# Kernel optimization log

Measured on AMD Instinct MI355X. Metric: run time of the kernel, lower is better.

Reference implementation:

```python
"""Two-layer hybrid decoder trunk (causal).

Layer 0 (even): RMSNorm -> one combined projection partitioned into
  head group A: stick-breaking attention (8 heads x 64, no positional encoding, strictly causal)
  head group B: sliding-window (128) grouped-query attention (8 q heads / 2 kv heads x 64)
                with learned per-head sinks and the shared T5 relative-position bias
  -> concatenation of both groups -> one output projection -> residual add.
Layer 1 (odd): RMSNorm -> multi-head latent attention (DeepSeek-V3 style, low-rank q and kv,
  decoupled rotary key) -> residual add.
Every layer: RMSNorm -> SwiGLU FFN -> residual add. Final RMSNorm.

Inputs: x (BATCH, SEQ, D_MODEL) float32, positions (BATCH, SEQ) int32, weights.
Output: (BATCH, SEQ, D_MODEL).
"""
import math
import jax, jax.numpy as jnp
from jax import lax
import numpy as np

D_MODEL = 1024
BATCH = 4
SEQ = 4096
DEPTH = 2

BLOCK = 128
EPS = 1e-6
HEAD_DIM = 64
SB_HEADS = 8
SW_HEADS = 8
SW_KV_HEADS = 2
WINDOW = 128
SB_WIDTH = SB_HEADS * HEAD_DIM
SW_Q_WIDTH = SW_HEADS * HEAD_DIM
SW_KV_WIDTH = SW_KV_HEADS * HEAD_DIM
EVEN_SPLITS = [SB_WIDTH, SB_WIDTH, SB_WIDTH, SW_Q_WIDTH, SW_KV_WIDTH, SW_KV_WIDTH]
EVEN_IN_WIDTH = sum(EVEN_SPLITS)
EVEN_OUT_WIDTH = SB_WIDTH + SW_Q_WIDTH
REL_BUCKETS = 32
REL_MAX_DIST = 128
MLA_HEADS = 16
MLA_NOPE_DIM = 64
MLA_ROPE_DIM = 32
MLA_V_DIM = 64
MLA_Q_RANK = 384
MLA_KV_RANK = 256
MLA_DOWN_WIDTH = MLA_Q_RANK + MLA_KV_RANK + MLA_ROPE_DIM
ROPE_THETA = 10000.0
FFN_HIDDEN = -(-8 * D_MODEL // (3 * 256)) * 256
N_EVEN = (DEPTH + 1) // 2
N_ODD = DEPTH // 2


F32 = jnp.float32


def rmsnorm(x, g):
    xf = x.astype(F32)
    y = xf * lax.rsqrt(jnp.mean(xf * xf, axis=-1, keepdims=True) + EPS)
    return (y * g.astype(F32)).astype(x.dtype)


def t5_bucket(rel):
    max_exact = REL_BUCKETS // 2
    rel = jnp.maximum(rel, 0)
    relf = jnp.maximum(rel, 1).astype(F32)
    large = max_exact + (jnp.log(relf / max_exact) / math.log(REL_MAX_DIST / max_exact)
                         * (REL_BUCKETS - max_exact)).astype(jnp.int32)
    large = jnp.minimum(large, REL_BUCKETS - 1)
    return jnp.where(rel < max_exact, rel, large)


def stick_breaking_attention(q, k, v):
    B_, S, H, d = q.shape
    nb = S // BLOCK
    scale = d ** -0.5
    qb = q.reshape(B_, nb, BLOCK, H, d).transpose(1, 0, 3, 2, 4)
    key_pos = jnp.arange(S)

    def one_block(args):
        q_blk, i = args
        z = jnp.einsum('bhqd,bshd->bhqs', q_blk, k, preferred_element_type=F32) * scale
        q_pos = i * BLOCK + jnp.arange(BLOCK)
        causal = key_pos[None, :] < q_pos[:, None]
        log_beta = jax.nn.log_sigmoid(z)
        log_1m_beta = jnp.where(causal, jax.nn.log_sigmoid(-z), 0.0)
        between = lax.cumsum(log_1m_beta, axis=3, reverse=True) - log_1m_beta
        w = jnp.where(causal, jnp.exp(log_beta + between), 0.0)
        return jnp.einsum('bhqs,bshd->bqhd', w.astype(v.dtype), v)

    out = lax.map(one_block, (qb, jnp.arange(nb)))
    return out.transpose(1, 0, 2, 3, 4).reshape(B_, S, H * d)


def sliding_window_attention(q, k, v, sinks, rel_bias_table):
    B_, S, Hq, d = q.shape
    Hkv = k.shape[2]
    G = Hq // Hkv
    nb = S // BLOCK
    qb = q.reshape(B_, nb, BLOCK, Hkv, G, d)

    def banded(t):
        tb = t.reshape(B_, nb, BLOCK, Hkv, d)
        prev = jnp.concatenate([jnp.zeros_like(tb[:, :1]), tb[:, :-1]], axis=1)
        return jnp.concatenate([prev, tb], axis=2)

    kb, vb = banded(k), banded(v)
    logits = jnp.einsum('bnqkgd,bnskd->bnkgqs', qb, kb, preferred_element_type=F32) * d ** -0.5
    rel = BLOCK + jnp.arange(BLOCK)[:, None] - jnp.arange(2 * BLOCK)[None, :]
    in_window = (rel >= 0) & (rel < WINDOW)
    key_pos = (jnp.arange(nb)[:, None] - 1) * BLOCK + jnp.arange(2 * BLOCK)[None, :]
    valid = in_window[None] & (key_pos >= 0)[:, None, :]
    bias = rel_bias_table.astype(F32)[t5_bucket(rel)]
    bias = bias.transpose(2, 0, 1).reshape(Hkv, G, BLOCK, 2 * BLOCK)
    logits = jnp.where(valid[None, :, None, None], logits + bias, -jnp.inf)
    sink = sinks.astype(F32).reshape(Hkv, G)[:, :, None, None]
    m = jnp.maximum(jnp.max(logits, axis=-1, keepdims=True), sink)
    p = jnp.exp(logits - m)
    p = p / (jnp.sum(p, axis=-1, keepdims=True) + jnp.exp(sink - m))
    out = jnp.einsum('bnkgqs,bnskd->bnqkgd', p.astype(v.dtype), vb)
    return out.reshape(B_, S, Hq * d)


def rope(x, positions):
    half = x.shape[-1] // 2
    freqs = ROPE_THETA ** (-jnp.arange(half, dtype=F32) / half)
    ang = positions.astype(F32)[..., None] * freqs
    cos = jnp.cos(ang)[:, :, None, :]
    sin = jnp.sin(ang)[:, :, None, :]
    x1 = x[..., :half].astype(F32)
    x2 = x[..., half:].astype(F32)
    return jnp.concatenate([x1 * cos - x2 * sin, x2 * cos + x1 * sin], axis=-1).astype(x.dtype)


def mla_attention(q_nope, q_rope, k_nope, k_rope, v):
    B_, S, H, _ = q_nope.shape
    nb = S // BLOCK
    scale = (MLA_NOPE_DIM + MLA_ROPE_DIM) ** -0.5
    qn = q_nope.reshape(B_, nb, BLOCK, H, MLA_NOPE_DIM).transpose(1, 0, 2, 3, 4)
    qr = q_rope.reshape(B_, nb, BLOCK, H, MLA_ROPE_DIM).transpose(1, 0, 2, 3, 4)
    key_pos = jnp.arange(S)

    def one_block(args):
        qn_blk, qr_blk, i = args
        s = (jnp.einsum('bqhd,bshd->bhqs', qn_blk, k_nope, preferred_element_type=F32)
             + jnp.einsum('bqhr,bsr->bhqs', qr_blk, k_rope, preferred_element_type=F32)) * scale
        q_pos = i * BLOCK + jnp.arange(BLOCK)
        s = jnp.where(key_pos[None, :] <= q_pos[:, None], s, -jnp.inf)
        p = jax.nn.softmax(s, axis=-1)
        return jnp.einsum('bhqs,bshd->bqhd', p.astype(v.dtype), v)

    out = lax.map(one_block, (qn, qr, jnp.arange(nb)))
    return out.transpose(1, 0, 2, 3, 4).reshape(B_, S, H * MLA_V_DIM)


def even_mixer(h, w_in, sinks, rel_bias_table, w_out):
    B_, S, _ = h.shape
    proj = h @ w_in
    q_a, k_a, v_a, q_b, k_b, v_b = jnp.split(proj, list(np.cumsum(EVEN_SPLITS)[:-1]), axis=-1)
    hd = lambda t, n: t.reshape(B_, S, n, HEAD_DIM)
    o_a = stick_breaking_attention(hd(q_a, SB_HEADS), hd(k_a, SB_HEADS), hd(v_a, SB_HEADS))
    o_b = sliding_window_attention(hd(q_b, SW_HEADS), hd(k_b, SW_KV_HEADS), hd(v_b, SW_KV_HEADS),
                                   sinks, rel_bias_table)
    return jnp.concatenate([o_a, o_b], axis=-1) @ w_out


def mla_mixer(h, positions, w_down, q_norm, w_uq, kv_norm, w_ukv, w_o):
    B_, S, _ = h.shape
    down = h @ w_down
    c_q = down[..., :MLA_Q_RANK]
    c_kv = down[..., MLA_Q_RANK:MLA_Q_RANK + MLA_KV_RANK]
    k_rope = down[..., MLA_Q_RANK + MLA_KV_RANK:]
    q = (rmsnorm(c_q, q_norm) @ w_uq).reshape(B_, S, MLA_HEADS, MLA_NOPE_DIM + MLA_ROPE_DIM)
    q_nope = q[..., :MLA_NOPE_DIM]
    q_rope = rope(q[..., MLA_NOPE_DIM:], positions)
    kv = (rmsnorm(c_kv, kv_norm) @ w_ukv).reshape(B_, S, MLA_HEADS, MLA_NOPE_DIM + MLA_V_DIM)
    k_nope = kv[..., :MLA_NOPE_DIM]
    v = kv[..., MLA_NOPE_DIM:]
    k_rope = rope(k_rope[:, :, None, :], positions)[:, :, 0, :]
    return mla_attention(q_nope, q_rope, k_nope, k_rope, v) @ w_o


def swiglu(h, w_gate, w_up, w_down):
    return (jax.nn.silu(h @ w_gate) * (h @ w_up)) @ w_down


def setup_inputs(seed: int = 0) -> dict:
    key = jax.random.key(seed)
    ks = jax.random.split(key, 20)
    nrm = lambda k, shape, fan_in: jax.random.normal(k, shape, F32) * fan_in ** -0.5
    gain = lambda k, shape: 1.0 + 0.02 * jax.random.normal(k, shape, F32)
    x = jax.random.normal(ks[0], (BATCH, SEQ, D_MODEL), F32)
    offsets = jax.random.randint(ks[1], (BATCH, 1), 0, 1024, dtype=jnp.int32)
    positions = (jnp.arange(SEQ, dtype=jnp.int32)[None, :] + offsets).astype(jnp.int32)
    return {
        "x": x,
        "positions": positions,
        "attn_norm": gain(ks[2], (DEPTH, D_MODEL)),
        "ffn_norm": gain(ks[3], (DEPTH, D_MODEL)),
        "even_w_in": nrm(ks[4], (N_EVEN, D_MODEL, EVEN_IN_WIDTH), D_MODEL),
        "even_sinks": 0.5 * jax.random.normal(ks[5], (N_EVEN, SW_HEADS), F32),
        "even_w_out": nrm(ks[6], (N_EVEN, EVEN_OUT_WIDTH, D_MODEL), EVEN_OUT_WIDTH),
        "rel_bias_table": 0.5 * jax.random.normal(ks[7], (REL_BUCKETS, SW_HEADS), F32),
        "mla_w_down": nrm(ks[8], (N_ODD, D_MODEL, MLA_DOWN_WIDTH), D_MODEL),
        "mla_q_norm": gain(ks[9], (N_ODD, MLA_Q_RANK)),
        "mla_w_uq": nrm(ks[10], (N_ODD, MLA_Q_RANK, MLA_HEADS * (MLA_NOPE_DIM + MLA_ROPE_DIM)), MLA_Q_RANK),
        "mla_kv_norm": gain(ks[11], (N_ODD, MLA_KV_RANK)),
        "mla_w_ukv": nrm(ks[12], (N_ODD, MLA_KV_RANK, MLA_HEADS * (MLA_NOPE_DIM + MLA_V_DIM)), MLA_KV_RANK),
        "mla_w_o": nrm(ks[13], (N_ODD, MLA_HEADS * MLA_V_DIM, D_MODEL), MLA_HEADS * MLA_V_DIM),
        "ffn_w_gate": nrm(ks[14], (DEPTH, D_MODEL, FFN_HIDDEN), D_MODEL),
        "ffn_w_up": nrm(ks[15], (DEPTH, D_MODEL, FFN_HIDDEN), D_MODEL),
        "ffn_w_down": nrm(ks[16], (DEPTH, FFN_HIDDEN, D_MODEL), FFN_HIDDEN),
        "final_norm": gain(ks[17], (D_MODEL,)),
    }


def reference(x, positions, attn_norm, ffn_norm, even_w_in, even_sinks, even_w_out, rel_bias_table,
              mla_w_down, mla_q_norm, mla_w_uq, mla_kv_norm, mla_w_ukv, mla_w_o,
              ffn_w_gate, ffn_w_up, ffn_w_down, final_norm):
    for layer in range(DEPTH):
        h = rmsnorm(x, attn_norm[layer])
        if layer % 2 == 0:
            e = layer // 2
            x = x + even_mixer(h, even_w_in[e], even_sinks[e], rel_bias_table, even_w_out[e])
        else:
            o = layer // 2
            x = x + mla_mixer(h, positions, mla_w_down[o], mla_q_norm[o], mla_w_uq[o],
                              mla_kv_norm[o], mla_w_ukv[o], mla_w_o[o])
        h = rmsnorm(x, ffn_norm[layer])
        x = x + swiglu(h, ffn_w_gate[layer], ffn_w_up[layer], ffn_w_down[layer])
    return rmsnorm(x, final_norm)
```

## Files before the change

### kernel.hip

```cpp
#include <hip/hip_runtime.h>
#include <cstdio>
#include <cstdint>

#ifndef MK_ONE_LAUNCH
#define MK_ONE_LAUNCH 1
#endif
#ifndef PROBE_MASK
#define PROBE_MASK 0
#endif
#ifndef USE_FAST_GEMM
#define USE_FAST_GEMM 1
#endif
#ifndef USE_FAST_SB
#define USE_FAST_SB 1
#endif
#ifndef USE_FAST_SWA
#define USE_FAST_SWA 1
#endif
#ifndef USE_FAST_MLA
#define USE_FAST_MLA 1
#endif

#define GAS __attribute__((address_space(1)))
#define LAS __attribute__((address_space(3)))
// ... 451 lines not shown
        return;
    }
    const int ncb = g.N / 64, units = (M / 32) * ncb;
    for (int u = gw; u < units; u += NGW) {
        const int r0 = (u / ncb) * 32, c0 = (u % ncb) * 64;
        f32x4 acc[2][4];
#pragma unroll
        for (int a = 0; a < 2; ++a)
#pragma unroll
            for (int b = 0; b < 4; ++b) acc[a][b] = (f32x4){0.f, 0.f, 0.f, 0.f};
        for (int k0 = 0; k0 < K; k0 += 32) {
            bf16x8 af[2], bfr[4];
#pragma unroll
            for (int a = 0; a < 2; ++a) af[a] = *(const bf16x8*)(g.A + (size_t)(r0 + 16 * a + fr) * K + k0 + 8 * fq);
#pragma unroll
            for (int b = 0; b < 4; ++b) bfr[b] = *(const bf16x8*)(g.Bt + (size_t)(c0 + 16 * b + fr) * K + k0 + 8 * fq);
#pragma unroll
            for (int a = 0; a < 2; ++a)
#pragma unroll
                for (int b = 0; b < 4; ++b) acc[a][b] = __builtin_amdgcn_mfma_f32_16x16x32_bf16(af[a], bfr[b], acc[a][b], 0, 0, 0);
        }
        if (g.kind == G_RESID) {
#pragma unroll
            for (int a = 0; a < 2; ++a)
#pragma unroll
                for (int r = 0; r < 4; ++r) { const int row = r0 + 16 * a + 4 * fq + r; float ss = 0.f;
#pragma unroll
                    for (int b = 0; b < 4; ++b) { const int col = c0 + 16 * b + fr; const size_t o = (size_t)row * DM + col; const float v = (g.base ? g.base[o] : bf2f(F.XN[o])) + acc[a][b][r]; if (g.xout) g.xout[o] = v; if (g.xn) g.xn[o] = (bf16)f2bf(v); ss += v * v; }
                    ss += __shfl_xor(ss, 1); ss += __shfl_xor(ss, 2); ss += __shfl_xor(ss, 4); ss += __shfl_xor(ss, 8);
                    if (fr == 0) atomicAdd(g.stat_out + (size_t)row * 16, ss); }
        } else {
            const int hh = c0 >> 7; const Route rt = route(F, g.rmode, hh); const int cin = c0 & 127;
            if (rt.wc0only && cin != 0) continue;
#pragma unroll
            for (int a = 0; a < 2; ++a)
#pragma unroll
                for (int r = 0; r < 4; ++r) { const int row = r0 + 16 * a + 4 * fq + r; const float rs = row_rstd(g.stat, row, g.nslots, g.inv_dim);
                    float v[4]; float ss = 0.f;
#pragma unroll
                    for (int b = 0; b < 4; ++b) { v[b] = acc[a][b][r] * rs; ss += v[b] * v[b]; }
                    if (rt.rope) { const f32x2 cs = F.CS[(size_t)row * 16 + fr];
#pragma unroll
                        for (int p = 0; p < 2; ++p) { const float x1 = v[2 * p], x2 = v[2 * p + 1]; v[2 * p] = x1 * cs.x - x2 * cs.y; v[2 * p + 1] = x2 * cs.x + x1 * cs.y; } }
#pragma unroll
                    for (int b = 0; b < 4; ++b) { if (rt.wc0only && b >= 2) break; rt.dst[(size_t)row * rt.pitch + rt.col + cin + 16 * b + fr] = (bf16)f2bf(v[b]); }
                    if (rt.stat) { ss += __shfl_xor(ss, 1); ss += __shfl_xor(ss, 2); ss += __shfl_xor(ss, 4); ss += __shfl_xor(ss, 8); if (fr == 0) atomicAdd(rt.stat + (size_t)row * 16, ss); } }
        }
    }
}

__device__ __forceinline__ float dot8(const float* q, const u32x4 c) {
    return q[0] * __builtin_bit_cast(float, c.x << 16) + q[1] * __builtin_bit_cast(float, c.x & 0xffff0000u) + q[2] * __builtin_bit_cast(float, c.y << 16) + q[3] * __builtin_bit_cast(float, c.y & 0xffff0000u)
         + q[4] * __builtin_bit_cast(float, c.z << 16) + q[5] * __builtin_bit_cast(float, c.z & 0xffff0000u) + q[6] * __builtin_bit_cast(float, c.w << 16) + q[7] * __builtin_bit_cast(float, c.w & 0xffff0000u);
}
__device__ __forceinline__ void axpy8(float* o, float al, float p, const u32x4 c) {
    o[0] = o[0] * al + p * __builtin_bit_cast(float, c.x << 16); o[1] = o[1] * al + p * __builtin_bit_cast(float, c.x & 0xffff0000u);
    o[2] = o[2] * al + p * __builtin_bit_cast(float, c.y << 16); o[3] = o[3] * al + p * __builtin_bit_cast(float, c.y & 0xffff0000u);
    o[4] = o[4] * al + p * __builtin_bit_cast(float, c.z << 16); o[5] = o[5] * al + p * __builtin_bit_cast(float, c.z & 0xffff0000u);
    o[6] = o[6] * al + p * __builtin_bit_cast(float, c.w << 16); o[7] = o[7] * al + p * __builtin_bit_cast(float, c.w & 0xffff0000u);
}
__device__ __forceinline__ void naive_sb(const Frame& F) {
    const int gw = F.bid * NWAVES + F.wave, NGW = F.G * NWAVES;
    for (int u = gw; u < BATCH * 8 * (SEQ / 64); u += NGW) {
        const int blk = u % (SEQ / 64), h = (u / (SEQ / 64)) % 8, b = u / (SEQ / 64 * 8);
        const int t = blk * 64 + F.lane; const size_t rowq = (size_t)b * SEQ + t;
        float q[64], o[64];
#pragma unroll
        for (int d = 0; d < 64; ++d) { q[d] = bf2f(F.QKV0[rowq * N0 + h * 64 + d]); o[d] = 0.f; }
        float carry = 0.f;
        for (int s = blk * 64 + 63; s >= 0; --s) {
            const bf16* kr = F.QKV0 + ((size_t)b * SEQ + s) * N0 + 512 + h * 64; const bf16* vr = kr + 512;
            float y = 0.f;
#pragma unroll
            for (int d = 0; d < 8; ++d) y += dot8(q + 8 * d, ((const u32x4*)kr)[d]);
            const bool valid = s < t;
            const float sp = fmaxf(y, 0.f) + __builtin_amdgcn_logf(1.0f + __builtin_amdgcn_exp2f(-fabsf(y)));
            const float w = valid ? __builtin_amdgcn_exp2f((y - sp) + carry) : 0.f;
            if (valid) carry -= sp;
#pragma unroll
            for (int d = 0; d < 8; ++d) axpy8(o + 8 * d, 1.0f, w, ((const u32x4*)vr)[d]);
        }
#pragma unroll
        for (int d = 0; d < 64; ++d) F.AO[rowq * DM + h * 64 + d] = (bf16)f2bf(o[d]);
    }
}
__device__ __forceinline__ float t5_bias2(const Frame& F, int rel, int h) {
    int bk = rel;
    if (rel >= 16) { bk = 16 + (int)(log2f((float)rel * 0.0625f) * (16.0f / 3.0f)); bk = bk > 31 ? 31 : bk; }
    return F.relb[bk * 8 + h] * LOG2E;
}
__device__ __forceinline__ void naive_swa(const Frame& F) {
    const int gw = F.bid * NWAVES + F.wave, NGW = F.G * NWAVES;
    for (int u = gw; u < BATCH * 8 * (SEQ / 64); u += NGW) {
        const int blk = u % (SEQ / 64), h = (u / (SEQ / 64)) % 8, b = u / (SEQ / 64 * 8), kvh = h >> 2;
        const int t = blk * 64 + F.lane; const size_t rowq = (size_t)b * SEQ + t;
        float q[64], o[64];
#pragma unroll
        for (int d = 0; d < 64; ++d) { q[d] = bf2f(F.QKV0[rowq * N0 + 1536 + h * 64 + d]); o[d] = 0.f; }
        float m = F.sinks[h] * LOG2E, l = 1.0f;
        const int s_lo = blk * 64 - 127 < 0 ? 0 : blk * 64 - 127;
        for (int s = s_lo; s <= blk * 64 + 63; ++s) {
            const bf16* kr = F.QKV0 + ((size_t)b * SEQ + s) * N0 + 2048 + kvh * 64; const bf16* vr = kr + 128;
            float y = 0.f;
#pragma unroll
            for (int d = 0; d < 8; ++d) y += dot8(q + 8 * d, ((const u32x4*)kr)[d]);
            const int rel = t - s; const bool valid = rel >= 0 && rel < 128;
            const float lg = valid ? y + t5_bias2(F, rel & 127, h) : -INFINITY;
            const float mn = fmaxf(m, lg), al = __builtin_amdgcn_exp2f(m - mn), p = __builtin_amdgcn_exp2f(lg - mn);
            l = l * al + p; m = mn;
#pragma unroll
            for (int d = 0; d < 8; ++d) axpy8(o + 8 * d, al, p, ((const u32x4*)vr)[d]);
        }
        const float il = 1.0f / l;
#pragma unroll
        for (int d = 0; d < 64; ++d) F.AO[rowq * DM + 512 + h * 64 + d] = (bf16)f2bf(o[d] * il);
    }
}
__device__ __forceinline__ void naive_mla(const Frame& F) {
    const int gw = F.bid * NWAVES + F.wave, NGW = F.G * NWAVES;
    for (int u = gw; u < BATCH * 16 * (SEQ / 64); u += NGW) {
        const int blk = (SEQ / 64 - 1) - u % (SEQ / 64), h = (u / (SEQ / 64)) % 16, b = u / (SEQ / 64 * 16);
        const int t = blk * 64 + F.lane; const size_t rowq = (size_t)b * SEQ + t;
        float q[96], o[64];
#pragma unroll
        for (int d = 0; d < 64; ++d) { q[d] = bf2f(F.QN[rowq * 1024 + h * 64 + d]); o[d] = 0.f; }
#pragma unroll
        for (int d = 0; d < 32; ++d) q[64 + d] = bf2f(F.QR[rowq * 512 + h * 32 + d]);
        float m = -1e30f, l = 0.f;
        for (int s = 0; s <= blk * 64 + 63; ++s) {
            const size_t rk = (size_t)b * SEQ + s; const bf16* kn = F.KN + rk * 1024 + h * 64; const bf16* kr = F.KR + rk * 32; const bf16* vr = F.VV + rk * 1024 + h * 64;
            float y = 0.f;
#pragma unroll
            for (int d = 0; d < 8; ++d) y += dot8(q + 8 * d, ((const u32x4*)kn)[d]);
#pragma unroll
            for (int d = 0; d < 4; ++d) y += dot8(q + 64 + 8 * d, ((const u32x4*)kr)[d]);
            const float lg = s <= t ? y : -INFINITY;
            const float mn = fmaxf(m, lg), al = __builtin_amdgcn_exp2f(m - mn), p = __builtin_amdgcn_exp2f(lg - mn);
            l = l * al + p; m = mn;
#pragma unroll
            for (int d = 0; d < 8; ++d) axpy8(o + 8 * d, al, p, ((const u32x4*)vr)[d]);
        }
        const float il = 1.0f / l;
#pragma unroll
        for (int d = 0; d < 64; ++d) F.AO[rowq * DM + h * 64 + d] = (bf16)f2bf(o[d] * il);
    }
}
__device__ __forceinline__ void final_norm_phase(const Frame& F) {
    const int gw = F.bid * NWAVES + F.wave, NGW = F.G * NWAVES;
    for (int m = gw; m < M; m += NGW) {
        const float rs = row_rstd(F.ST + (size_t)4 * M * 16, m, 16, 1.0f / DM);
        f32x4* xr = (f32x4*)(F.out + (size_t)m * DM) + F.lane; const f32x4* gr = (const f32x4*)F.final_norm + F.lane;
#pragma unroll
        for (int j = 0; j < 4; ++j) { const f32x4 v = xr[64 * j], g = gr[64 * j]; xr[64 * j] = v * rs * g; }
    }
}

namespace att {
typedef float f32x16 __attribute__((ext_vector_type(16)));
typedef short v4i16_t __attribute__((ext_vector_type(4)));
typedef __bf16 bf16x2_t __attribute__((ext_vector_type(2)));
constexpr int NSLOT = 3, SLOT_K = 12288, SLOT_V = 8192, OFF_K = 0, OFF_V = NSLOT * SLOT_K, OFF_FLAG = OFF_V + NSLOT * SLOT_V, OFF_TB = OFF_FLAG + 64, ATT_LDS = OFF_TB + 512;
__device__ __forceinline__ unsigned cvtpk(float lo, float hi) { f32x2 v = {lo, hi}; bf16x2_t b = __builtin_convertvector(v, bf16x2_t); return __builtin_bit_cast(unsigned, b); }
__device__ __forceinline__ void glds16(const void* gsrc, unsigned lds_dst) { unsigned keep;
    asm volatile("s_mov_b32 %0, m0\n\ts_mov_b32 m0, %2\n\ts_nop 0\n\tglobal_load_lds_dwordx4 %1, off\n\ts_mov_b32 m0, %0" : "=&s"(keep) : "v"(gsrc), "s"(lds_dst) : "memory"); }
#define ATT_WAIT_BAR(N) asm volatile("s_waitcnt vmcnt(" #N ") lgkmcnt(0)\n\ts_barrier" ::: "memory")
__device__ __forceinline__ int crow(int r, int hi) { return (r & 3) + 8 * (r >> 2) + 4 * hi; }

template <int MODE> __device__ __forceinline__ void attn_unit(const Frame& F, LAS unsigned char* lds, int b, int h, int qb) {
    const int tid = F.tid, lane = F.lane, wid = F.wave, r32 = lane & 31, hi = lane >> 5;
    constexpr int ND2 = MODE == 2 ? 6 : 4;
    const int q0 = qb * 256, qw0 = q0 + 32 * wid, qg = qw0 + r32;
    const size_t rowq = (size_t)b * SEQ + qg, rowb = (size_t)b * SEQ;
    const bf16 *Qp, *Qr = nullptr, *Kb, *Vb, *KRb = nullptr; int pK, pV; bf16* Op;
    if (MODE == 0) { Qp = F.QKV0 + rowq * N0 + h * 64; Kb = F.QKV0 + rowb * N0 + 512 + h * 64; Vb = Kb + 512; pK = pV = N0; Op = F.AO + rowq * DM + h * 64; }
    else if (MODE == 1) { Qp = F.QKV0 + rowq * N0 + 1536 + h * 64; Kb = F.QKV0 + rowb * N0 + 2048 + (h >> 2) * 64; Vb = Kb + 128; pK = pV = N0; Op = F.AO + rowq * DM + 512 + h * 64; }
    else { Qp = F.QN + rowq * 1024 + h * 64; Qr = F.QR + rowq * 512 + h * 32; Kb = F.KN + rowb * 1024 + h * 64; KRb = F.KR + rowb * 32; Vb = F.VV + rowb * 1024 + h * 64; pK = pV = 1024; Op = F.AO + rowq * DM + h * 64; }
    int t_first, t_step, NT;
    if (MODE == 0) { t_first = q0 / 64 + 3; t_step = -1; NT = q0 / 64 + 4; }
    else if (MODE == 1) { const int tlo = q0 / 64 - 2 < 0 ? 0 : q0 / 64 - 2; t_first = tlo; t_step = 1; NT = q0 / 64 + 4 - tlo; }
    else { t_first = 0; t_step = 1; NT = q0 / 64 + 4; }
    const bf16* ksrc = Kb + (size_t)lane * pK + wid * 8;
    const bf16* krsrc = MODE == 2 ? KRb + (size_t)lane * 32 + (wid & 3) * 8 : nullptr;
    const bf16* vsrc = Vb + (size_t)(16 * (wid & 3) + (lane >> 2)) * pV + (wid >> 2) * 32 + (lane & 3) * 8;
    const unsigned lds0 = (unsigned)(uintptr_t)lds;
#define ATT_ISSUE(ti, slot) do { const int kb_ = 64 * (ti); const unsigned so_ = (unsigned)(slot); \
        glds16(ksrc + (size_t)kb_ * pK, (unsigned)__builtin_amdgcn_readfirstlane(lds0 + OFF_K + so_ * SLOT_K + wid * 1024)); \
        if (MODE == 2 && wid < 4) glds16(krsrc + (size_t)kb_ * 32, (unsigned)__builtin_amdgcn_readfirstlane(lds0 + OFF_K + so_ * SLOT_K + (8 + wid) * 1024)); \
        glds16(vsrc + (size_t)kb_ * pV, (unsigned)__builtin_amdgcn_readfirstlane(lds0 + OFF_V + so_ * SLOT_V + wid * 1024)); } while (0)
    ATT_ISSUE(t_first, 0);
    if (NT > 1) ATT_ISSUE(t_first + t_step, 1);
    bf16x8 qr[ND2];
#pragma unroll
    for (int c2 = 0; c2 < 4; ++c2) qr[c2] = *(const bf16x8*)(Qp + 16 * c2 + 8 * hi);
    if (MODE == 2) { qr[ND2 - 2] = *(const bf16x8*)(Qr + 8 * hi); qr[ND2 - 1] = *(const bf16x8*)(Qr + 16 + 8 * hi); }
    LAS float* tb = (LAS float*)(lds + OFF_TB);
    volatile LAS unsigned* flg = (volatile LAS unsigned*)(lds + OFF_FLAG);
    if (MODE == 1 && tid < 128) tb[tid] = t5_bias2(F, tid, h);
    f32x16 o[2]; o[0] = f32x16{}; o[1] = f32x16{};
    float m_run = MODE == 1 ? F.sinks[h] * LOG2E : -1e30f, l_run = (MODE == 1 && hi == 0) ? 1.0f : 0.0f, C = 1.0f;
    const LAS unsigned char* kp0 = lds + OFF_K + hi * 1024 + r32 * 16;
    const LAS unsigned char* vp0 = lds + OFF_V + ((lane >> 4) & 1) * 32 + (lane & 3) * 8 + (4 * hi + ((lane & 15) >> 2)) * 64;
    int slot = 0;
    for (int i = 0; i < NT; ++i) {
        if (i == 0 || i + 1 >= NT) ATT_WAIT_BAR(0);
        else if (MODE == 2 && wid < 4) ATT_WAIT_BAR(3);
        else ATT_WAIT_BAR(2);
        if (MODE == 0 && i > 0) { const LAS unsigned* fp = (const LAS unsigned*)(lds + OFF_FLAG) + ((i - 1) & 1) * 8; unsigned a = 1u;
#pragma unroll
            for (int w = 0; w < 8; ++w) a &= fp[w];
            if (__builtin_amdgcn_readfirstlane(a)) break; }
        if (i + 2 < NT) ATT_ISSUE(t_first + (i + 2) * t_step, slot == 0 ? 2 : slot - 1);
        const int kb = 64 * (t_first + i * t_step);
        bool skip, need_mask;
        if (MODE == 0) { skip = kb >= qw0 + 31; need_mask = kb + 63 >= qw0; }
        else if (MODE == 1) { skip = kb > qw0 + 31 || kb + 63 < qw0 - 127; need_mask = true; }
        else { skip = kb > qw0 + 31; need_mask = kb + 63 > qw0; }
        if (!skip) {
            f32x16 s0 = f32x16{}, s1 = f32x16{};
            const LAS unsigned char* kp = kp0 + slot * SLOT_K;
#pragma unroll
            for (int c2 = 0; c2 < ND2; ++c2) {
                const bf16x8 k0 = *(const LAS bf16x8*)(kp + c2 * 2048), k1 = *(const LAS bf16x8*)(kp + c2 * 2048 + 512);
                s0 = __builtin_amdgcn_mfma_f32_32x32x16_bf16(k0, qr[c2], s0, 0, 0, 0);
                s1 = __builtin_amdgcn_mfma_f32_32x32x16_bf16(k1, qr[c2], s1, 0, 0, 0);
            }
            u32x4 pw[4];
            if (MODE == 0) {
                float om[32], be[32];
#pragma unroll
                for (int r = 0; r < 16; ++r) {
                    { const float e = __builtin_amdgcn_exp2f(fminf(s0[r], 64.0f)), d = __builtin_amdgcn_rcpf(1.0f + e); om[r] = d; be[r] = e * d; }
                    { const float e = __builtin_amdgcn_exp2f(fminf(s1[r], 64.0f)), d = __builtin_amdgcn_rcpf(1.0f + e); om[16 + r] = d; be[16 + r] = e * d; }
                }
                if (need_mask) {
#pragma unroll
                    for (int r = 0; r < 16; ++r) { const int key = kb + crow(r, hi);
                        if (key >= qg) { om[r] = 1.0f; be[r] = 0.0f; }
                        if (key + 32 >= qg) { om[16 + r] = 1.0f; be[16 + r] = 0.0f; } }
                }
                float ga[8], gb[8];
#pragma unroll
                for (int gi = 0; gi < 8; ++gi) { const float gp = (om[4 * gi] * om[4 * gi + 1]) * (om[4 * gi + 2] * om[4 * gi + 3]);
                    const auto rr = __builtin_amdgcn_permlane32_swap(__float_as_uint(gp), __float_as_uint(gp), false, false); ga[gi] = __uint_as_float(rr[0]); gb[gi] = __uint_as_float(rr[1]); }
                float R = C, Rm[8];
#pragma unroll
                for (int gi = 7; gi >= 0; --gi) { const float Rb = R; R *= gb[gi]; const float Ra = R; R *= ga[gi]; Rm[gi] = hi ? Rb : Ra; }
                C = R;
#pragma unroll
                for (int gi = 0; gi < 8; ++gi) { float P = Rm[gi];
                    be[4 * gi + 3] *= P; P *= om[4 * gi + 3]; be[4 * gi + 2] *= P; P *= om[4 * gi + 2]; be[4 * gi + 1] *= P; P *= om[4 * gi + 1]; be[4 * gi] *= P; }
#pragma unroll
                for (int k = 0; k < 4; ++k) pw[k] = (u32x4){cvtpk(be[8 * k], be[8 * k + 1]), cvtpk(be[8 * k + 2], be[8 * k + 3]), cvtpk(be[8 * k + 4], be[8 * k + 5]), cvtpk(be[8 * k + 6], be[8 * k + 7])};
            } else {
                if (MODE == 1) {
#pragma unroll
                    for (int r = 0; r < 16; ++r) { const int rel = qg - (kb + crow(r, hi));
                        s0[r] = (rel >= 0 && rel < 128) ? s0[r] + tb[rel & 127] : -INFINITY;
                        s1[r] = (rel - 32 >= 0 && rel - 32 < 128) ? s1[r] + tb[(rel - 32) & 127] : -INFINITY; }
                } else if (need_mask) {
#pragma unroll
                    for (int r = 0; r < 16; ++r) { const int key = kb + crow(r, hi); if (key > qg) s0[r] = -INFINITY; if (key + 32 > qg) s1[r] = -INFINITY; }
                }
                float mx = fmaxf(s0[0], s1[0]);
#pragma unroll
                for (int r = 1; r < 16; ++r) mx = fmaxf(mx, fmaxf(s0[r], s1[r]));
                { const auto rr = __builtin_amdgcn_permlane32_swap(__float_as_uint(mx), __float_as_uint(mx), false, false); mx = fmaxf(__uint_as_float(rr[0]), __uint_as_float(rr[1])); }
                const float mn = fmaxf(m_run, mx);
                if (__any(mn > m_run)) { const float al = __builtin_amdgcn_exp2f(m_run - mn); l_run *= al; m_run = mn;
#pragma unroll
                    for (int r = 0; r < 16; ++r) { o[0][r] *= al; o[1][r] *= al; } }
                float ls = 0.f;
#pragma unroll
                for (int r = 0; r < 16; ++r) { s0[r] = __builtin_amdgcn_exp2f(s0[r] - m_run); s1[r] = __builtin_amdgcn_exp2f(s1[r] - m_run); ls += s0[r] + s1[r]; }
                l_run += ls;
                pw[0] = (u32x4){cvtpk(s0[0], s0[1]), cvtpk(s0[2], s0[3]), cvtpk(s0[4], s0[5]), cvtpk(s0[6], s0[7])};
                pw[1] = (u32x4){cvtpk(s0[8], s0[9]), cvtpk(s0[10], s0[11]), cvtpk(s0[12], s0[13]), cvtpk(s0[14], s0[15])};
                pw[2] = (u32x4){cvtpk(s1[0], s1[1]), cvtpk(s1[2], s1[3]), cvtpk(s1[4], s1[5]), cvtpk(s1[6], s1[7])};
                pw[3] = (u32x4){cvtpk(s1[8], s1[9]), cvtpk(s1[10], s1[11]), cvtpk(s1[12], s1[13]), cvtpk(s1[14], s1[15])};
            }
            const LAS unsigned char* vp = vp0 + slot * SLOT_V;
#pragma unroll
            for (int dh = 0; dh < 2; ++dh)
#pragma unroll
                for (int ks = 0; ks < 4; ++ks) {
                    const v4i16_t lo = __builtin_amdgcn_ds_read_tr16_b64_v4i16((LAS v4i16_t*)(vp + dh * 4096 + ks * 1024));
                    const v4i16_t hi4 = __builtin_amdgcn_ds_read_tr16_b64_v4i16((LAS v4i16_t*)(vp + dh * 4096 + ks * 1024 + 512));
                    const bf16x8 vf = (bf16x8){lo[0], lo[1], lo[2], lo[3], hi4[0], hi4[1], hi4[2], hi4[3]};
                    o[dh] = __builtin_amdgcn_mfma_f32_32x32x16_bf16(vf, __builtin_bit_cast(bf16x8, pw[ks]), o[dh], 0, 0, 0);
                }
        }
        if (MODE == 0) { const unsigned small = __all(C < 1.17549435e-38f) ? 1u : 0u; if (lane == 0) flg[(i & 1) * 8 + wid] = small; }
        slot = slot == 2 ? 0 : slot + 1;
    }
    float sc = 1.0f;
    if (MODE != 0) { const auto rr = __builtin_amdgcn_permlane32_swap(__float_as_uint(l_run), __float_as_uint(l_run), false, false); sc = 1.0f / (__uint_as_float(rr[0]) + __uint_as_float(rr[1])); }
#pragma unroll
    for (int dh = 0; dh < 2; ++dh)
#pragma unroll
        for (int g = 0; g < 4; ++g)
            *(u32x2*)(Op + 32 * dh + 8 * g + 4 * hi) = (u32x2){cvtpk(o[dh][4 * g] * sc, o[dh][4 * g + 1] * sc), cvtpk(o[dh][4 * g + 2] * sc, o[dh][4 * g + 3] * sc)};
    ATT_WAIT_BAR(0);
#undef ATT_ISSUE
}
__device__ __forceinline__ void attn0_phase(const Frame& F, LAS unsigned char* lds) {
    const int vcu = (F.G % 8 == 0) ? (F.bid % 8) * (F.G / 8) + F.bid / 8 : F.bid;
    for (int p = vcu; p < 256; p += F.G) { const int bh = p >> 3, s = p & 7, b = bh >> 3, h = bh & 7;
#if USE_FAST_SB
        for (int k = 0; k < 2; ++k) attn_unit<0>(F, lds, b, h, k ? s : 15 - s);
#endif
#if USE_FAST_SWA
        for (int k = 0; k < 2; ++k) attn_unit<1>(F, lds, b, h, k ? s : 15 - s);
#endif
    }
}
__device__ __forceinline__ void attn1_phase(const Frame& F, LAS unsigned char* lds) {
    const int vcu = (F.G % 8 == 0) ? (F.bid % 8) * (F.G / 8) + F.bid / 8 : F.bid;
    for (int p = vcu; p < 256; p += F.G) { const int bh = p >> 2, s = p & 3, b = bh >> 4, h = bh & 15;
        for (int k = 0; k < 4; ++k) attn_unit<2>(F, lds, b, h, k == 0 ? 15 - s : (k == 1 ? 11 - s : (k == 2 ? 4 + s : s))); }
}
}

#define RLX_AGENT __ATOMIC_RELAXED, __HIP_MEMORY_SCOPE_AGENT
#define XB_TMO      128
#define XB_XCNT(j)  (256  + 64 * (j))
#define XB_XSUB(j)  (1280 + 64 * (j))
#define XB_XGEN(j)  (2304 + 64 * (j))
#define XB_TOP      3328
#define XB_TOPGEN   3392
#define XCD_BAR_WORDS 3456
#define XB_SPIN_CAP (1u << 22)
__device__ __forceinline__ unsigned xb_ld(unsigned* p)              { return __hip_atomic_load(p, __ATOMIC_RELAXED, __HIP_MEMORY_SCOPE_AGENT); }
__device__ __forceinline__ unsigned xb_add(unsigned* p, unsigned v) { return __hip_atomic_fetch_add(p, v, __ATOMIC_RELAXED, __HIP_MEMORY_SCOPE_AGENT); }
__device__ __forceinline__ unsigned xb_xcc_id() { return (unsigned)__builtin_amdgcn_s_getreg((3 << 11) | 20) & 0xFu; }
#define XB_SPIN(cond, bar) do { unsigned _sp = 0; while (cond) { __builtin_amdgcn_s_sleep(1); \
    if ((++_sp & 255u) == 0u) { if (xb_ld(&(bar)[XB_TMO])) break; if (_sp > XB_SPIN_CAP) { atomicAdd(&(bar)[XB_TMO], 1u); break; } } } } while (0)
struct XcdBarrier { unsigned* bar; unsigned x; volatile LAS unsigned* st; };
__device__ __forceinline__ XcdBarrier xcd_barrier_post(unsigned* bar, volatile LAS unsigned* st) {
    XcdBarrier b; b.bar = bar; b.x = xb_xcc_id(); b.st = st;
    if (threadIdx.x == 0) (void)xb_add(&bar[XB_XCNT(b.x)], 1u);
    return b;
}
__device__ __forceinline__ void xcd_barrier_complete(unsigned* bar, unsigned x, unsigned& nloc, unsigned& nx) {
    const unsigned G = gridDim.x * gridDim.y * gridDim.z;
    unsigned sum, cnt, mine, sp = 0u;
    for (;;) {
        sum = 0u; cnt = 0u; mine = 0u;
#pragma unroll
        for (unsigned j = 0; j < 16; ++j) { const unsigned c = xb_ld(&bar[XB_XCNT(j)]); sum += c; cnt += (c > 0u) ? 1u : 0u; mine = (j == x) ? c : mine; }
        if (sum == G) break;
        __builtin_amdgcn_s_sleep(1);
        if ((++sp & 255u) == 0u) { if (xb_ld(&bar[XB_TMO])) break; if (sp > XB_SPIN_CAP) { atomicAdd(&bar[XB_TMO], 1u); break; } }
    }
    nloc = mine > 0u ? mine : 1u; nx = cnt > 0u ? cnt : 1u;
}
__device__ __forceinline__ void xcd_barrier(const XcdBarrier& b) {
    asm volatile("s_waitcnt vmcnt(0)" ::: "memory");
    __syncthreads();
    if (threadIdx.x == 0) {
        unsigned* bar = b.bar;
        __builtin_amdgcn_s_waitcnt(0);
        unsigned nloc = b.st[0], nx = b.st[1];
        if (nloc == 0u) { xcd_barrier_complete(bar, b.x, nloc, nx); b.st[0] = nloc; b.st[1] = nx; }
        const unsigned old = xb_add(&bar[XB_XSUB(b.x)], 1u);
        const unsigned gen = old / nloc;
        if (old + 1u == (gen + 1u) * nloc) {
            __builtin_amdgcn_fence(__ATOMIC_RELEASE, "agent");
            asm volatile("s_waitcnt vmcnt(0)" ::: "memory");
            const unsigned og = xb_add(&bar[XB_TOP], 1u);
            const unsigned tg = og / nx;
            if (og + 1u == (tg + 1u) * nx) xb_add(&bar[XB_TOPGEN], 1u);
            else XB_SPIN(xb_ld(&bar[XB_TOPGEN]) == tg, bar);
            __builtin_amdgcn_fence(__ATOMIC_ACQUIRE, "agent");
            xb_add(&bar[XB_XGEN(b.x)], 1u);
            asm volatile("s_waitcnt vmcnt(0)" ::: "memory");
        } else {
            XB_SPIN(xb_ld(&bar[XB_XGEN(b.x)]) == gen, bar);
            __builtin_amdgcn_fence(__ATOMIC_ACQUIRE, "agent");
            asm volatile("s_waitcnt vmcnt(0)" ::: "memory");
        }
    }
    __syncthreads();
}
constexpr int RING_BYTES = 131072, LDSCTL_OFF = RING_BYTES, MISC_OFF = LDSCTL_OFF + 320;
constexpr int LDS_BYTES = 147456;
constexpr int CW_BAR = 4096;

constexpr int N_PHASES = 14;
__device__ __forceinline__ GemmDesc gemm_desc(const Frame& F, int ph) {
    GemmDesc g; float* ST = F.ST; const size_t S1 = (size_t)M * 16;
    g.A = F.XN; g.Bt = F.W_IN; g.N = DM; g.K = DM; g.kind = G_RESID; g.rmode = 0; g.stat = ST; g.nslots = 16; g.inv_dim = 1.0f / DM;
    g.base = nullptr; g.xout = nullptr; g.xn = F.XN; g.stat_out = ST; g.hout = F.H;
    if (ph == 1) { g.Bt = F.W_IN; g.N = N0; g.kind = G_ROWSCALE; g.rmode = R_QKV0; }
    else if (ph == 3) { g.A = F.AO; g.Bt = F.W_OUT; g.base = F.x; g.stat_out = ST + S1; }
    else if (ph == 4) { g.Bt = F.W_GU0; g.N = NGU; g.kind = G_SWIGLU; g.stat = ST + S1; }
    else if (ph == 5) { g.A = F.H; g.Bt = F.W_DN0; g.K = FFH; g.stat_out = ST + 2 * S1; }
    else if (ph == 6) { g.Bt = F.W_MD; g.N = NMD; g.kind = G_ROWSCALE; g.rmode = R_MD; g.stat = ST + 2 * S1; }
    else if (ph == 7) { g.A = F.CQ; g.Bt = F.W_UQ; g.N = NUQ; g.K = QRANK; g.kind = G_ROWSCALE; g.rmode = R_UQ; g.stat = F.SQ; g.nslots = 12; g.inv_dim = 1.0f / QRANK; }
    else if (ph == 8) { g.A = F.CKV; g.Bt = F.W_UKV; g.N = NUKV; g.K = KVRANK; g.kind = G_ROWSCALE; g.rmode = R_UKV; g.stat = F.SKV; g.nslots = 8; g.inv_dim = 1.0f / KVRANK; }
    else if (ph == 10) { g.A = F.AO; g.Bt = F.W_O; g.stat_out = ST + 3 * S1; }
    else if (ph == 11) { g.Bt = F.W_GU1; g.N = NGU; g.kind = G_SWIGLU; g.stat = ST + 3 * S1; }
    else { g.A = F.H; g.Bt = F.W_DN1; g.K = FFH; g.xn = nullptr; g.xout = F.out; g.stat_out = ST + 4 * S1; }
    return g;
}

struct Args { const void* in[18]; float* out; unsigned char* ws; int ph_lo, ph_hi; };
__global__ void __launch_bounds__(NTHR, 2) mk_fwd(Args a) {
    extern __shared__ __attribute__((aligned(16))) unsigned char lds_raw[];
    LAS unsigned char* lds = (LAS unsigned char*)lds_raw;
    Frame F;
    F.tid = threadIdx.x; F.lane = F.tid & 63; F.wave = __builtin_amdgcn_readfirstlane(F.tid >> 6); F.G = gridDim.x; F.bid = blockIdx.x;
    F.x = (const float*)a.in[0]; F.pos = (const int*)a.in[1]; F.attn_norm = (const float*)a.in[2]; F.ffn_norm = (const float*)a.in[3]; F.w_in = (const float*)a.in[4]; F.sinks = (const float*)a.in[5];
    F.w_out = (const float*)a.in[6]; F.relb = (const float*)a.in[7]; F.w_md = (const float*)a.in[8]; F.q_norm = (const float*)a.in[9]; F.w_uq = (const float*)a.in[10]; F.kv_norm = (const float*)a.in[11];
    F.w_ukv = (const float*)a.in[12]; F.w_o = (const float*)a.in[13]; F.w_gate = (const float*)a.in[14]; F.w_up = (const float*)a.in[15]; F.w_down = (const float*)a.in[16]; F.final_norm = (const float*)a.in[17];
    F.out = a.out; F.ws = a.ws; unsigned char* ws = a.ws;
    F.W_IN = (bf16*)(ws + WS_W_IN); F.W_OUT = (bf16*)(ws + WS_W_OUT); F.W_GU0 = (bf16*)(ws + WS_W_GU0); F.W_DN0 = (bf16*)(ws + WS_W_DN0); F.W_MD = (bf16*)(ws + WS_W_MD);
    F.W_UQ = (bf16*)(ws + WS_W_UQ); F.W_UKV = (bf16*)(ws + WS_W_UKV); F.W_O = (bf16*)(ws + WS_W_O); F.W_GU1 = (bf16*)(ws + WS_W_GU1); F.W_DN1 = (bf16*)(ws + WS_W_DN1);
    F.ST = (float*)(ws + WS_ST); F.SQ = (float*)(ws + WS_SQ); F.SKV = (float*)(ws + WS_SKV); F.CS = (f32x2*)(ws + WS_CS);
    F.XN = (bf16*)(ws + WS_XN); F.AO = (bf16*)(ws + WS_AO); F.QKV0 = (bf16*)(ws + WS_QKV0); F.H = (bf16*)(ws + WS_H); F.CQ = (bf16*)(ws + WS_CQ); F.CKV = (bf16*)(ws + WS_CKV);
    F.KR = (bf16*)(ws + WS_KR); F.QN = (bf16*)(ws + WS_QN); F.QR = (bf16*)(ws + WS_QR); F.KN = (bf16*)(ws + WS_KN); F.VV = (bf16*)(ws + WS_VV);

    for (int u = F.tid; u < (LDS_BYTES - LDSCTL_OFF) / 4; u += NTHR) ((LAS unsigned*)(lds + LDSCTL_OFF))[u] = 0u;
    __syncthreads();
    XcdBarrier bar; bar.bar = (unsigned*)(ws + WS_CTL) + CW_BAR; bar.x = 0; bar.st = nullptr;
    if (a.ph_hi - a.ph_lo > 1) bar = xcd_barrier_post((unsigned*)(ws + WS_CTL) + CW_BAR, (volatile LAS unsigned*)(lds + MISC_OFF) + 8);
    for (int ph = a.ph_lo; ph < a.ph_hi; ++ph) {
#if PROBE_MASK
      for (int rep = 0; rep <= ((PROBE_MASK >> ph) & 1); ++rep) {
        if (rep) xcd_barrier(bar);
#endif
        { int t_; asm volatile("v_mov_b32 %0, %1" : "=v"(t_) : "v"(threadIdx.x)); F.tid = t_; F.lane = t_ & 63; }
        if (ph == 0) p0_prologue(F, lds);
        else if (ph == 2) {
#if !USE_FAST_SB
            naive_sb(F);
#endif
#if !USE_FAST_SWA
            naive_swa(F);
#endif
#if USE_FAST_SB || USE_FAST_SWA
            att::attn0_phase(F, lds);
#endif
        }
        else if (ph == 9) {
#if USE_FAST_MLA
            att::attn1_phase(F, lds);
#else
            naive_mla(F);
#endif
        }
        else if (ph == 13) final_norm_phase(F);
        else {
            const GemmDesc g = gemm_desc(F, ph);
#if USE_FAST_GEMM
            const pg8::Gemm pg{g.A, g.Bt, M, g.N, g.K}; pg8::StaticOrder S; S.init(M, g.N, F.G, F.bid);
            if (g.kind == G_ROWSCALE) { const pg8::EpiRowScale E{&F, g.rmode, g.stat, g.nslots, g.inv_dim}; pg8::gemm_phase<pg8::EpiRowScale, pg8::StaticOrder, true, true>(lds, pg, S, E); }
            else if (g.kind == G_SWIGLU) { const pg8::EpiSwiGLU E{g.hout, g.stat, g.nslots, g.inv_dim}; pg8::gemm_phase<pg8::EpiSwiGLU, pg8::StaticOrder, true, true>(lds, pg, S, E); }
            else { const pg8::EpiResid E{g.base, g.xout, g.xn, F.XN, g.stat_out}; pg8::gemm_phase<pg8::EpiResid, pg8::StaticOrder, true, true>(lds, pg, S, E); }
#else
            naive_gemm_phase(F, g);
#endif
        }
#if PROBE_MASK
      }
#endif
        if (ph + 1 < a.ph_hi && ph != 7) xcd_barrier(bar);
    }
}

extern "C" void kernel_launch(void* const* d_in, const int* in_sizes, int n_in, void* d_out, int out_size, void* d_ws, size_t ws_size, hipStream_t stream) {
    static int grid = 0;
    if (grid == 0) {
        if (n_in != 18 || in_sizes[0] != M * DM || out_size != M * DM || ws_size < WS_END) { fprintf(stderr, "kernel_launch: unexpected problem shape / workspace (n_in %d, ws %zu)\n", n_in, ws_size); grid = -1; return; }
        int dev = 0, cus = 0;
        if (hipGetDevice(&dev) != hipSuccess || hipDeviceGetAttribute(&cus, hipDeviceAttributeMultiprocessorCount, dev) != hipSuccess) { grid = -1; return; }
        if (hipFuncSetAttribute((const void*)mk_fwd, hipFuncAttributeMaxDynamicSharedMemorySize, LDS_BYTES) != hipSuccess) { fprintf(stderr, "kernel_launch: hipFuncSetAttribute failed\n"); grid = -1; return; }
        grid = cus;
    }
    if (grid < 0) return;
    Args a{};
    for (int i = 0; i < 18; ++i) a.in[i] = d_in[i];
    a.out = (float*)d_out; a.ws = (unsigned char*)d_ws;
#if MK_ONE_LAUNCH
    if (hipMemsetAsync((char*)d_ws + WS_CTL, 0, 65536, stream) != hipSuccess) { fprintf(stderr, "kernel_launch: memset failed\n"); return; }
    a.ph_lo = 0; a.ph_hi = N_PHASES;
    void* kargs[] = {&a};
    const hipError_t e = hipLaunchCooperativeKernel((const void*)mk_fwd, dim3(grid), dim3(NTHR), kargs, LDS_BYTES, stream);
    if (e != hipSuccess) fprintf(stderr, "kernel_launch: cooperative launch failed: %s (grid %d)\n", hipGetErrorString(e), grid);
#else
    for (int ph = 0; ph < N_PHASES; ++ph) {
        a.ph_lo = ph; a.ph_hi = ph + 1;
        hipLaunchKernelGGL(mk_fwd, dim3(grid), dim3(NTHR), LDS_BYTES, stream, a);
    }
#endif
}
```

Baseline: 1.406 ms.

## Add dedicated software-pipelined MLA attention unit with lazy softmax rescaling

```diff
diff --git a/kernel.hip b/kernel.hip
--- a/kernel.hip
+++ b/kernel.hip
@@ -777,6 +777,153 @@
     ATT_WAIT_BAR(0);
 #undef ATT_ISSUE
 }
+
+constexpr int MSLOT = 20480, MKV = 12288, MNS = 4;
+template <bool MASK>
+__device__ __forceinline__ void mla_step(u32x4 (&pw)[4], f32x16 (&o)[2], f32x16& negm, float& m_run, float& l_run, const bf16x8 (&qr)[6],
+                                         const LAS unsigned char* kp, const LAS unsigned char* vp, int kb, int qg, int hi) {
+    constexpr float THRL = 8.0f;
+    __builtin_amdgcn_sched_barrier(0);
+    f32x16 S0 = negm, S1 = negm;
+#pragma unroll
+    for (int c2 = 0; c2 < 6; ++c2) {
+        const bf16x8 k0 = *(const LAS bf16x8*)(kp + c2 * 2048), k1 = *(const LAS bf16x8*)(kp + c2 * 2048 + 512);
+        S0 = __builtin_amdgcn_mfma_f32_32x32x16_bf16(k0, qr[c2], S0, 0, 0, 0);
+        S1 = __builtin_amdgcn_mfma_f32_32x32x16_bf16(k1, qr[c2], S1, 0, 0, 0);
+    }
+    __builtin_amdgcn_sched_barrier(0);
+    if (MASK) {
+#pragma unroll
+        for (int r = 0; r < 16; ++r) { const int key = kb + crow(r, hi); if (key > qg) S0[r] = -INFINITY; if (key + 32 > qg) S1[r] = -INFINITY; }
+    }
+    float mx = __builtin_fmaxf(__builtin_fmaxf(S0[0], S0[1]), S1[0]), my = __builtin_fmaxf(__builtin_fmaxf(S0[2], S0[3]), S1[1]);
+    mx = __builtin_fmaxf(__builtin_fmaxf(mx, S1[2]), S1[3]);
+#pragma unroll
+    for (int r = 4; r < 16; r += 4) { mx = __builtin_fmaxf(__builtin_fmaxf(mx, S0[r]), S0[r + 1]); my = __builtin_fmaxf(__builtin_fmaxf(my, S0[r + 2]), S0[r + 3]);
+        mx = __builtin_fmaxf(__builtin_fmaxf(mx, S1[r]), S1[r + 1]); my = __builtin_fmaxf(__builtin_fmaxf(my, S1[r + 2]), S1[r + 3]); }
+    mx = __builtin_fmaxf(mx, my);
+    { const auto rr = __builtin_amdgcn_permlane32_swap(__float_as_uint(mx), __float_as_uint(mx), false, false); mx = __builtin_fmaxf(__uint_as_float(rr[0]), __uint_as_float(rr[1])); }
+    bool resc = false; float f = 1.0f;
+    if (__any(mx > THRL)) {
+        const float dl = __builtin_fmaxf(mx, 0.f); m_run += dl; f = __builtin_amdgcn_exp2f(-dl); l_run *= f; resc = true;
+#pragma unroll
+        for (int r = 0; r < 16; ++r) { S0[r] -= dl; S1[r] -= dl; negm[r] = -m_run; }
+    }
+    __builtin_amdgcn_sched_barrier(0);
+#pragma unroll
+    for (int dh = 0; dh < 2; ++dh)
+#pragma unroll
+        for (int ks = 0; ks < 4; ++ks) {
+            const v4i16_t lo = __builtin_amdgcn_ds_read_tr16_b64_v4i16((LAS v4i16_t*)(vp + dh * 4096 + ks * 1024));
+            const v4i16_t hi4 = __builtin_amdgcn_ds_read_tr16_b64_v4i16((LAS v4i16_t*)(vp + dh * 4096 + ks * 1024 + 512));
+            const bf16x8 vf = (bf16x8){lo[0], lo[1], lo[2], lo[3], hi4[0], hi4[1], hi4[2], hi4[3]};
+            o[dh] = __builtin_amdgcn_mfma_f32_32x32x16_bf16(vf, __builtin_bit_cast(bf16x8, pw[ks]), o[dh], 0, 0, 0);
+        }
+    float la = 0.f, lb = 0.f, lc = 0.f, ld = 0.f;
+#pragma unroll
+    for (int r = 0; r < 16; ++r) { S0[r] = __builtin_amdgcn_exp2f(S0[r]); S1[r] = __builtin_amdgcn_exp2f(S1[r]); }
+#pragma unroll
+    for (int r = 0; r < 16; r += 4) { la += S0[r]; lb += S0[r + 1]; lc += S0[r + 2]; ld += S0[r + 3]; la += S1[r]; lb += S1[r + 1]; lc += S1[r + 2]; ld += S1[r + 3]; }
+    l_run += (la + lb) + (lc + ld);
+    u32x4 pn[4];
+    pn[0] = (u32x4){cvtpk(S0[0], S0[1]), cvtpk(S0[2], S0[3]), cvtpk(S0[4], S0[5]), cvtpk(S0[6], S0[7])};
+    pn[1] = (u32x4){cvtpk(S0[8], S0[9]), cvtpk(S0[10], S0[11]), cvtpk(S0[12], S0[13]), cvtpk(S0[14], S0[15])};
+    pn[2] = (u32x4){cvtpk(S1[0], S1[1]), cvtpk(S1[2], S1[3]), cvtpk(S1[4], S1[5]), cvtpk(S1[6], S1[7])};
+    pn[3] = (u32x4){cvtpk(S1[8], S1[9]), cvtpk(S1[10], S1[11]), cvtpk(S1[12], S1[13]), cvtpk(S1[14], S1[15])};
+    __builtin_amdgcn_sched_group_barrier(0x100, 4, 0);
+#pragma unroll
+    for (int i = 0; i < 8; ++i) { __builtin_amdgcn_sched_group_barrier(0x008, 1, 0); if (i < 6) __builtin_amdgcn_sched_group_barrier(0x100, 2, 0); __builtin_amdgcn_sched_group_barrier(0x002, 10, 0); }
+    __builtin_amdgcn_sched_barrier(0);
+    pw[0] = pn[0]; pw[1] = pn[1]; pw[2] = pn[2]; pw[3] = pn[3];
+    if (resc) {
+#pragma unroll
+        for (int r = 0; r < 16; ++r) { o[0][r] *= f; o[1][r] *= f; }
+    }
+}
+__device__ __forceinline__ void mla_unit(const Frame& F, LAS unsigned char* lds, int b, int h, int qb) {
+    const int lane = F.lane, wid = F.wave, r32 = lane & 31, hi = lane >> 5;
+    const int q0 = qb * 256, qw0 = q0 + 32 * wid, qg = qw0 + r32;
+    const size_t rowq = (size_t)b * SEQ + qg, rowb = (size_t)b * SEQ;
+    const bf16* Qp = F.QN + rowq * 1024 + h * 64; const bf16* Qr = F.QR + rowq * 512 + h * 32;
+    const bf16* Kb = F.KN + rowb * 1024 + h * 64; const bf16* KRb = F.KR + rowb * 32; const bf16* Vb = F.VV + rowb * 1024 + h * 64; bf16* Op = F.AO + rowq * DM + h * 64;
+    const int NT = q0 / 64 + 4;
+    const bf16* ksrc = Kb + (size_t)lane * 1024 + wid * 8;
+    const bf16* krsrc = KRb + (size_t)lane * 32 + (wid & 3) * 8;
+    const bf16* vsrc = Vb + (size_t)(16 * (wid & 3) + (lane >> 2)) * 1024 + (wid >> 2) * 32 + (lane & 3) * 8;
+    const unsigned lds0 = (unsigned)(uintptr_t)lds;
+#define MLA_ISSUE(ti) do { const int kb_ = 64 * (ti); const unsigned so_ = lds0 + (unsigned)((ti) & 3) * MSLOT; \
+        glds16(ksrc + (size_t)kb_ * 1024, (unsigned)__builtin_amdgcn_readfirstlane(so_ + wid * 1024)); \
+        if (wid < 4) glds16(krsrc + (size_t)kb_ * 32, (unsigned)__builtin_amdgcn_readfirstlane(so_ + (8 + wid) * 1024)); \
+        glds16(vsrc + (size_t)kb_ * 1024, (unsigned)__builtin_amdgcn_readfirstlane(so_ + MKV + wid * 1024)); } while (0)
+#define MLA_WAIT(t) do { if ((t) + 1 >= NT) ATT_WAIT_BAR(0); else if (wid < 4) ATT_WAIT_BAR(3); else ATT_WAIT_BAR(2); } while (0)
+    MLA_ISSUE(0); MLA_ISSUE(1); MLA_ISSUE(2);
+    bf16x8 qr[6];
+#pragma unroll
+    for (int c2 = 0; c2 < 4; ++c2) qr[c2] = *(const bf16x8*)(Qp + 16 * c2 + 8 * hi);
+    qr[4] = *(const bf16x8*)(Qr + 8 * hi); qr[5] = *(const bf16x8*)(Qr + 16 + 8 * hi);
+    const LAS unsigned char* kp0 = lds + hi * 1024 + r32 * 16;
+    const LAS unsigned char* vp0 = lds + MKV + ((lane >> 4) & 1) * 32 + (lane & 3) * 8 + (4 * hi + ((lane & 15) >> 2)) * 64;
+    f32x16 o[2]; o[0] = f32x16{}; o[1] = f32x16{};
+    f32x16 negm; u32x4 pw[4];
+    float m_run, l_run = 0.f;
+    ATT_WAIT_BAR(0);
+    {
+        f32x16 pA0 = f32x16{}, pA1 = f32x16{};
+#pragma unroll
+        for (int c2 = 0; c2 < 6; ++c2) {
+            const bf16x8 k0 = *(const LAS bf16x8*)(kp0 + c2 * 2048), k1 = *(const LAS bf16x8*)(kp0 + c2 * 2048 + 512);
+            pA0 = __builtin_amdgcn_mfma_f32_32x32x16_bf16(k0, qr[c2], pA0, 0, 0, 0);
+            pA1 = __builtin_amdgcn_mfma_f32_32x32x16_bf16(k1, qr[c2], pA1, 0, 0, 0);
+        }
+        if (63 > qw0) {
+#pragma unroll
+            for (int r = 0; r < 16; ++r) { const int key = crow(r, hi); if (key > qg) pA0[r] = -INFINITY; if (key + 32 > qg) pA1[r] = -INFINITY; }
+        }
+        float mx = __builtin_fmaxf(pA0[0], pA1[0]);
+#pragma unroll
+        for (int r = 1; r < 16; ++r) mx = __builtin_fmaxf(mx, __builtin_fmaxf(pA0[r], pA1[r]));
+        { const auto rr = __builtin_amdgcn_permlane32_swap(__float_as_uint(mx), __float_as_uint(mx), false, false); mx = __builtin_fmaxf(__uint_as_float(rr[0]), __uint_as_float(rr[1])); }
+        m_run = mx; float ls = 0.f;
+#pragma unroll
+        for (int r = 0; r < 16; ++r) { pA0[r] = __builtin_amdgcn_exp2f(pA0[r] - mx); pA1[r] = __builtin_amdgcn_exp2f(pA1[r] - mx); negm[r] = -mx; ls += pA0[r] + pA1[r]; }
+        l_run = ls;
+        pw[0] = (u32x4){cvtpk(pA0[0], pA0[1]), cvtpk(pA0[2], pA0[3]), cvtpk(pA0[4], pA0[5]), cvtpk(pA0[6], pA0[7])};
+        pw[1] = (u32x4){cvtpk(pA0[8], pA0[9]), cvtpk(pA0[10], pA0[11]), cvtpk(pA0[12], pA0[13]), cvtpk(pA0[14], pA0[15])};
+        pw[2] = (u32x4){cvtpk(pA1[0], pA1[1]), cvtpk(pA1[2], pA1[3]), cvtpk(pA1[4], pA1[5]), cvtpk(pA1[6], pA1[7])};
+        pw[3] = (u32x4){cvtpk(pA1[8], pA1[9]), cvtpk(pA1[10], pA1[11]), cvtpk(pA1[12], pA1[13]), cvtpk(pA1[14], pA1[15])};
+    }
+    int t = 1;
+    for (; t < NT - 4; ++t) {
+        MLA_WAIT(t); if (t + 2 < NT) MLA_ISSUE(t + 2);
+        mla_step<false>(pw, o, negm, m_run, l_run, qr, kp0 + (t & 3) * MSLOT, vp0 + ((t - 1) & 3) * MSLOT, 64 * t, qg, hi);
+    }
+    for (; t < NT; ++t) {
+        MLA_WAIT(t); if (t + 2 < NT) MLA_ISSUE(t + 2);
+        mla_step<true>(pw, o, negm, m_run, l_run, qr, kp0 + (t & 3) * MSLOT, vp0 + ((t - 1) & 3) * MSLOT, 64 * t, qg, hi);
+    }
+    {
+        const LAS unsigned char* vp = vp0 + ((NT - 1) & 3) * MSLOT;
+#pragma unroll
+        for (int dh = 0; dh < 2; ++dh)
+#pragma unroll
+            for (int ks = 0; ks < 4; ++ks) {
+                const v4i16_t lo = __builtin_amdgcn_ds_read_tr16_b64_v4i16((LAS v4i16_t*)(vp + dh * 4096 + ks * 1024));
+                const v4i16_t hi4 = __builtin_amdgcn_ds_read_tr16_b64_v4i16((LAS v4i16_t*)(vp + dh * 4096 + ks * 1024 + 512));
+                const bf16x8 vf = (bf16x8){lo[0], lo[1], lo[2], lo[3], hi4[0], hi4[1], hi4[2], hi4[3]};
+                o[dh] = __builtin_amdgcn_mfma_f32_32x32x16_bf16(vf, __builtin_bit_cast(bf16x8, pw[ks]), o[dh], 0, 0, 0);
+            }
+    }
+    float sc;
+    { const auto rr = __builtin_amdgcn_permlane32_swap(__float_as_uint(l_run), __float_as_uint(l_run), false, false); sc = 1.0f / (__uint_as_float(rr[0]) + __uint_as_float(rr[1])); }
+#pragma unroll
+    for (int dh = 0; dh < 2; ++dh)
+#pragma unroll
+        for (int g = 0; g < 4; ++g)
+            *(u32x2*)(Op + 32 * dh + 8 * g + 4 * hi) = (u32x2){cvtpk(o[dh][4 * g] * sc, o[dh][4 * g + 1] * sc), cvtpk(o[dh][4 * g + 2] * sc, o[dh][4 * g + 3] * sc)};
+    ATT_WAIT_BAR(0);
+#undef MLA_ISSUE
+#undef MLA_WAIT
+}
 __device__ __forceinline__ void attn0_phase(const Frame& F, LAS unsigned char* lds) {
     const int vcu = (F.G % 8 == 0) ? (F.bid % 8) * (F.G / 8) + F.bid / 8 : F.bid;
     for (int p = vcu; p < 256; p += F.G) { const int bh = p >> 3, s = p & 7, b = bh >> 3, h = bh & 7;
@@ -791,7 +938,7 @@
 __device__ __forceinline__ void attn1_phase(const Frame& F, LAS unsigned char* lds) {
     const int vcu = (F.G % 8 == 0) ? (F.bid % 8) * (F.G / 8) + F.bid / 8 : F.bid;
     for (int p = vcu; p < 256; p += F.G) { const int bh = p >> 2, s = p & 3, b = bh >> 4, h = bh & 15;
-        for (int k = 0; k < 4; ++k) attn_unit<2>(F, lds, b, h, k == 0 ? 15 - s : (k == 1 ? 11 - s : (k == 2 ? 4 + s : s))); }
+        for (int k = 0; k < 4; ++k) mla_unit(F, lds, b, h, k == 0 ? 15 - s : (k == 1 ? 11 - s : (k == 2 ? 4 + s : s))); }
 }
 }
 
```

Result: faster. 1.327 ms (-5.6%).
